# Performance work log

Measured on AMD Instinct MI355X. Metric: run time of the kernel, lower is better.

## Reference

```python
import math
import jax
import jax.numpy as jnp
from jax import lax
import numpy as np

D_MODEL = 1024
BATCH = 16
SEQ = 4096
DEPTH = 4

CTX_LEN = 256
GRID_W = 64
D_MIX = D_MODEL
GROUP_W = D_MIX // 4
H_A = 4
HKV_A = 2
G_A = H_A // HKV_A
DH_A = GROUP_W // H_A
WINDOW = 128
BLK = 128
HY_W = GROUP_W
HY_ORDER = 2
HY_SHORT = 3
HY_BANDS = 16
HY_EMB = 1 + 2 * HY_BANDS
HY_HID = 64
HY_TARGET = 1e-2
HY_FAST = 0.3
HY_SLOW = 1.5
H_C = 4
DH_C = GROUP_W // H_C
CHUNK_C = 64
H_D = 4
DH_D = GROUP_W // (2 * H_D)
N_EXPERTS = 16
EC_CAPACITY = 2
D_EXPERT = D_MODEL
ROPE_BASE = 10000.0
EPS = 1e-6
NEG = -1e30
IN_SPLITS = (H_A * DH_A, HKV_A * DH_A, HKV_A * DH_A,
             3 * HY_W,
             H_C * DH_C, H_C * DH_C, H_C * DH_C, H_C * DH_C,
             4 * H_C,
             2 * H_D * DH_D, 2 * H_D * DH_D, 2 * H_D * DH_D)
IN_WIDTH = sum(IN_SPLITS)


def _rms(x, g):
    xf = x.astype(jnp.float32)
    y = xf * lax.rsqrt(jnp.mean(xf * xf, axis=-1, keepdims=True) + EPS)
    return y.astype(x.dtype) * g.astype(x.dtype)


def _split_cols(p):
    return jnp.split(p, np.cumsum(IN_SPLITS)[:-1].tolist(), axis=-1)


def _axial_tables(T, dh):
    rows = T // GRID_W
    r = jnp.broadcast_to(jnp.arange(rows, dtype=jnp.float32)[:, None], (rows, GRID_W)).reshape(T)
    col = jnp.broadcast_to(jnp.arange(GRID_W, dtype=jnp.float32)[None, :], (rows, GRID_W)).reshape(T)
    nf = dh // 4
    inv = ROPE_BASE ** (-jnp.arange(nf, dtype=jnp.float32) / nf)
    ang = jnp.stack([r[:, None] * inv, col[:, None] * inv], axis=1)
    return jnp.cos(ang), jnp.sin(ang)


def _rope2d(x, cos, sin):
    nf = x.shape[-1] // 4
    xr = x.reshape(*x.shape[:-1], 2, 2, nf)
    bshape = (x.shape[1],) + (1,) * (x.ndim - 3) + (2, nf)
    c = cos.reshape(bshape).astype(x.dtype)
    s = sin.reshape(bshape).astype(x.dtype)
    a, b = xr[..., 0, :], xr[..., 1, :]
    return jnp.stack([a * c - b * s, b * c + a * s], axis=-2).reshape(x.shape)


def _sink_softmax(s, sink):
    m = jnp.maximum(jnp.max(s, axis=-1, keepdims=True), sink)
    p = jnp.exp(s - m)
    return p / (jnp.sum(p, axis=-1, keepdims=True) + jnp.exp(sink - m))


def _window_gqa(qc, kc, vc, ql, kl, vl, q_gain, k_gain, sink, cos, sin, ctx_out):
    B, T = ql.shape[:2]
    S = kc.shape[1]
    nb = T // BLK
    scale = DH_A ** -0.5
    sink_hg = sink.astype(jnp.float32).reshape(HKV_A, G_A, 1, 1)
    kc = _rms(kc.reshape(B, S, HKV_A, DH_A), k_gain)
    vc = vc.reshape(B, S, HKV_A, DH_A)
    ql = _rope2d(_rms(ql.reshape(B, T, H_A, DH_A), q_gain), cos, sin)
    kl = _rope2d(_rms(kl.reshape(B, T, HKV_A, DH_A), k_gain), cos, sin)
    qb = ql.reshape(B, nb, BLK, HKV_A, G_A, DH_A)

    def windows(t):
        tp = jnp.pad(t, ((0, 0), (BLK, BLK), (0, 0), (0, 0))).reshape(B, nb + 2, BLK, HKV_A, DH_A)
        return jnp.concatenate([tp[:, :-2], tp[:, 1:-1], tp[:, 2:]], axis=2)

    kw = windows(kl)
    vw = windows(vl.reshape(B, T, HKV_A, DH_A))
    kpos = jnp.arange(-BLK, T + BLK).reshape(nb + 2, BLK)
    kpos = jnp.concatenate([kpos[:-2], kpos[1:-1], kpos[2:]], axis=1)
    qpos = jnp.arange(T).reshape(nb, BLK)
    valid = ((jnp.abs(qpos[:, :, None] - kpos[:, None, :]) <= WINDOW)
             & (kpos >= 0)[:, None, :] & (kpos < T)[:, None, :])
    s_loc = jnp.einsum('bnqhgd,bnkhd->bnhgqk', qb, kw).astype(jnp.float32) * scale
    s_loc = jnp.where(valid[None, :, None, None], s_loc, NEG)
    s_ctx = jnp.einsum('bnqhgd,bkhd->bnhgqk', qb, kc).astype(jnp.float32) * scale
    p = _sink_softmax(jnp.concatenate([s_loc, s_ctx], axis=-1), sink_hg).astype(vl.dtype)
    nk = 3 * BLK
    ol = (jnp.einsum('bnhgqk,bnkhd->bnqhgd', p[..., :nk], vw)
          + jnp.einsum('bnhgqk,bkhd->bnqhgd', p[..., nk:], vc)).reshape(B, T, H_A * DH_A)
    oc = None
    if ctx_out:
        qcg = _rms(qc.reshape(B, S, H_A, DH_A), q_gain).reshape(B, S, HKV_A, G_A, DH_A)
        sc = jnp.einsum('bqhgd,bkhd->bhgqk', qcg, kc).astype(jnp.float32) * scale
        pc = _sink_softmax(sc, sink_hg).astype(vc.dtype)
        oc = jnp.einsum('bhgqk,bkhd->bqhgd', pc, vc).reshape(B, S, H_A * DH_A)
    return oc, ol


def _hyena_spectra(L, fw1, fb1, freq, fw2, fb2, fw3):
    f32 = jnp.float32
    t = jnp.linspace(0.0, 1.0, L, dtype=f32)[:, None]
    w = 2.0 * math.pi * jnp.arange(L, dtype=f32)[:, None] / L
    bands = jnp.linspace(1e-4, HY_BANDS - 1, HY_BANDS, dtype=f32)
    z = jnp.concatenate([t, jnp.cos(bands * w), -jnp.sin(bands * w)], axis=-1)
    fr = freq.astype(f32)
    h = jnp.sin(fr * (z @ fw1.astype(f32) + fb1.astype(f32)))
    h = jnp.sin(fr * (h @ fw2.astype(f32) + fb2.astype(f32)))
    h = (h @ fw3.astype(f32)).reshape(L, 2, HY_ORDER, HY_W)
    deltas = jnp.abs(jnp.linspace(math.log(HY_TARGET) / HY_SLOW, math.log(HY_TARGET) / HY_FAST, HY_W, dtype=f32))
    h = h * jnp.exp(-t * deltas)[:, None, None, :]
    two_sided = jnp.concatenate([h[:, 0], jnp.zeros((1, HY_ORDER, HY_W), f32), jnp.flip(h[1:, 1], axis=0)], axis=0)
    two_sided = two_sided * lax.rsqrt(jnp.sum(two_sided * two_sided, axis=0, keepdims=True) + EPS)
    return jnp.fft.rfft(two_sided, axis=0)


def _fftconv(z, spec, bias):
    L = z.shape[1]
    zf = z.astype(jnp.float32)
    y = jnp.fft.irfft(jnp.fft.rfft(zf, n=2 * L, axis=1) * spec, n=2 * L, axis=1)[:, :L]
    return (y + zf * bias.astype(jnp.float32)).astype(z.dtype)


def _hyena_mixer(uc, ul, conv_w, fw1, fb1, freq, fw2, fb2, fw3, bias, ctx_out):
    def run(u):
        L = u.shape[1]
        up = jnp.pad(u, ((0, 0), (1, 1), (0, 0)))
        u = conv_w[0] * up[:, 0:L] + conv_w[1] * up[:, 1:L + 1] + conv_w[2] * up[:, 2:L + 2]
        v, x1, x2 = jnp.split(u, 3, axis=-1)
        spec = _hyena_spectra(L, fw1, fb1, freq, fw2, fb2, fw3)
        z = v
        for n, gate in enumerate((x1, x2)):
            z = gate * _fftconv(z, spec[:, n], bias[n])
        return z
    return (run(uc) if ctx_out else None), run(ul)


def _mlstm_scan(q, k, v, ig, lf, state, emit):
    B, H, T, d = q.shape
    nc = T // CHUNK_C

    def chunks(t):
        return jnp.moveaxis(t.reshape(B, H, nc, CHUNK_C, *t.shape[3:]), 2, 0)

    tril = jnp.tril(jnp.ones((CHUNK_C, CHUNK_C), dtype=bool))

    def step(carry, xs):
        C, n, m = carry
        qc, kc, vc, ic, fc = xs
        b = jnp.cumsum(fc, axis=-1)
        g_end = b[..., -1:] - b + ic
        m_new = jnp.maximum(b[..., -1] + m, jnp.max(g_end, axis=-1))
        w_prev = jnp.exp(b[..., -1] + m - m_new)
        w_tok = jnp.exp(g_end - m_new[..., None])
        C_new = w_prev[..., None, None] * C + jnp.einsum('bhs,bhse,bhsk->bhek', w_tok, vc, kc)
        n_new = w_prev[..., None] * n + jnp.einsum('bhs,bhsk->bhk', w_tok, kc)
        if not emit:
            return (C_new, n_new, m_new), None
        logw = jnp.where(tril, b[..., :, None] - b[..., None, :] + ic[..., None, :], NEG)
        inter = b + m[..., None]
        m_t = jnp.maximum(inter, jnp.max(logw, axis=-1))
        w_in = jnp.exp(inter - m_t)
        s = jnp.einsum('bhtk,bhsk->bhts', qc, kc) * jnp.exp(logw - m_t[..., None])
        num = w_in[..., None] * jnp.einsum('bhek,bhtk->bhte', C, qc) + jnp.einsum('bhts,bhse->bhte', s, vc)
        den = w_in * jnp.einsum('bhk,bhtk->bht', n, qc) + jnp.sum(s, axis=-1)
        h = num / jnp.maximum(jnp.abs(den), jnp.exp(-m_t))[..., None]
        return (C_new, n_new, m_new), h

    carry, hs = lax.scan(step, state, tuple(chunks(t) for t in (q, k, v, ig, lf)))
    if not emit:
        return None, carry
    return jnp.moveaxis(hs, 0, 2).reshape(B, H, T, d), carry


def _mlstm_mixer(pc, pl, b_gate, norm_gain, ctx_out):
    f32 = jnp.float32

    def prep(q, k, v, g):
        B, L = q.shape[:2]

        def heads(t):
            return jnp.swapaxes(t.reshape(B, L, H_C, DH_C), 1, 2).astype(f32)

        gates = jnp.moveaxis(g.reshape(B, L, 4, H_C).astype(f32) + b_gate.astype(f32), 1, -1)
        return heads(q), heads(k) * DH_C ** -0.5, heads(v), gates

    qc, kc, vc, oc_pre, gc = pc
    ql, kl, vl, ol_pre, gl = pl
    Qc, Kc, Vc, Gc = prep(qc, kc, vc, gc)
    Ql, Kl, Vl, Gl = prep(ql, kl, vl, gl)
    B = ql.shape[0]
    s0 = (jnp.zeros((B, H_C, DH_C, DH_C), f32), jnp.zeros((B, H_C, DH_C), f32), jnp.zeros((B, H_C), f32))
    lsig = jax.nn.log_sigmoid

    def flip(t):
        return jnp.flip(t, axis=2)

    hcf, sf = _mlstm_scan(Qc, Kc, Vc, Gc[:, 0], lsig(Gc[:, 2]), s0, ctx_out)
    hlf, _ = _mlstm_scan(Ql, Kl, Vl, Gl[:, 0], lsig(Gl[:, 2]), sf, True)
    hcb, sb = _mlstm_scan(flip(Qc), flip(Kc), flip(Vc), flip(Gc[:, 1]), flip(lsig(Gc[:, 3])), s0, ctx_out)
    hlb, _ = _mlstm_scan(flip(Ql), flip(Kl), flip(Vl), flip(Gl[:, 1]), flip(lsig(Gl[:, 3])), sb, True)

    def out(h, o_pre):
        B_, L = o_pre.shape[:2]
        h = jnp.swapaxes(h, 1, 2)
        o = jax.nn.sigmoid(o_pre.reshape(B_, L, H_C, DH_C).astype(f32))
        return (o * _rms(h, norm_gain)).astype(o_pre.dtype).reshape(B_, L, H_C * DH_C)

    yl = out(hlf + flip(hlb), ol_pre)
    yc = out(hcf + flip(hcb), oc_pre) if ctx_out else None
    return yc, yl


def _diff_attn(qc, kc, vc, ql, kl, vl, q_gain, k_gain, lq1, lk1, lq2, lk2, sub_gain, lam_init, cos, sin, ctx_out):
    B, T = ql.shape[:2]
    S = kc.shape[1]
    nb = T // BLK
    scale = DH_D ** -0.5
    f32 = jnp.float32
    lam = (jnp.exp(jnp.sum(lq1.astype(f32) * lk1.astype(f32)))
           - jnp.exp(jnp.sum(lq2.astype(f32) * lk2.astype(f32))) + lam_init)
    kc = _rms(kc.reshape(B, S, H_D, 2, DH_D), k_gain)
    vc = vc.reshape(B, S, H_D, 2 * DH_D)
    ql = _rope2d(_rms(ql.reshape(B, T, H_D, 2, DH_D), q_gain), cos, sin)
    kl = _rope2d(_rms(kl.reshape(B, T, H_D, 2, DH_D), k_gain), cos, sin)
    k_all = jnp.concatenate([kl, kc], axis=1)
    v_all = jnp.concatenate([vl.reshape(B, T, H_D, 2 * DH_D), vc], axis=1)

    def attend(q, k, v):
        s = jnp.einsum('bqhcd,bkhcd->bhcqk', q, k).astype(f32) * scale
        p = jax.nn.softmax(s, axis=-1)
        a = (p[:, :, 0] - lam * p[:, :, 1]).astype(v.dtype)
        return jnp.einsum('bhqk,bkhe->bqhe', a, v)

    def post(o):
# ... rest of the reference not shown
```

## Files before the change

kernel.hip:

```cpp
#define DUPMASK 0
#include <hip/hip_runtime.h>
#include <stdint.h>
#include <stdio.h>

typedef unsigned short bf16_t;
typedef short bf16x8 __attribute__((ext_vector_type(8)));
typedef short s16x4 __attribute__((ext_vector_type(4)));
typedef float f32x4 __attribute__((ext_vector_type(4)));
typedef float f32x16 __attribute__((ext_vector_type(16)));
typedef unsigned u32x4 __attribute__((ext_vector_type(4)));
typedef unsigned u32x2 __attribute__((ext_vector_type(2)));
#define LAS __attribute__((address_space(3)))

#define NB 16
#define TL 4096
#define TCX 256
#define DM 1024
#define NROWL 65536
#define NROWC 4096
#define NROW 69632
#define PW 2304
#define INW 3088
#define NEXP 16
#define CAPL 512
// ... 576 lines not shown
          for (int i = 0; i < 4; ++i) nxt[i] = *(const float4*)(s2 + 256 * i + 4 * lane); }
        const float* mod = MOD + (size_t)(row < NROWL ? (row >> 12) : 16) * 6144 + (WHICH == 1 ? 0 : 3072);
        float ss = 0.f;
#pragma unroll
        for (int i = 0; i < 4; ++i) ss += cur[i].x * cur[i].x + cur[i].y * cur[i].y + cur[i].z * cur[i].z + cur[i].w * cur[i].w;
        ss = wave_sum(ss);
        const float inv = rsqrtf(ss * (1.0f / 1024.0f) + EPSF);
        float part[16];
#pragma unroll
        for (int j = 0; j < 16; ++j) part[j] = 0.f;
#pragma unroll
        for (int i = 0; i < 4; ++i) { const int k = 256 * i + 4 * lane;
            const float4 v = cur[i];
            const float4 g = *(const float4*)(gain + k), sh = *(const float4*)(mod + k), sc = *(const float4*)(mod + 1024 + k);
            float4 h; h.x = v.x * inv * g.x * (1.f + sc.x) + sh.x; h.y = v.y * inv * g.y * (1.f + sc.y) + sh.y; h.z = v.z * inv * g.z * (1.f + sc.z) + sh.z; h.w = v.w * inv * g.w * (1.f + sc.w) + sh.w;
            u32x2 w; w.x = pack_bf16(h.x, h.y); w.y = pack_bf16(h.z, h.w);
            *(u32x2*)(U + (size_t)row * DM + k) = w;
#pragma unroll
            for (int j = 0; j < 16; ++j) { const float4 wv = *(const float4*)(Wg + j * 1024 + k); part[j] += h.x * wv.x + h.y * wv.y + h.z * wv.z + h.w * wv.w; }
            asm volatile("" ::: "memory"); }
#pragma unroll
        for (int i = 0; i < 4; ++i) cur[i] = nxt[i];
        float v8[8], v4[4], v2[2], v1;
        { const bool up = (lane & 32) != 0;
#pragma unroll
          for (int j = 0; j < 8; ++j) { const float send = up ? part[j] : part[8 + j], keep = up ? part[8 + j] : part[j]; v8[j] = keep + __shfl_xor(send, 32); } }
        { const bool up = (lane & 16) != 0;
#pragma unroll
          for (int j = 0; j < 4; ++j) { const float send = up ? v8[j] : v8[4 + j], keep = up ? v8[4 + j] : v8[j]; v4[j] = keep + __shfl_xor(send, 16); } }
        { const bool up = (lane & 8) != 0;
#pragma unroll
          for (int j = 0; j < 2; ++j) { const float send = up ? v4[j] : v4[2 + j], keep = up ? v4[2 + j] : v4[j]; v2[j] = keep + __shfl_xor(send, 8); } }
        { const bool up = (lane & 4) != 0; const float send = up ? v2[0] : v2[1], keep = up ? v2[1] : v2[0]; v1 = keep + __shfl_xor(send, 4); }
        v1 += __shfl_xor(v1, 2); v1 += __shfl_xor(v1, 1);
        const int jx = ((lane >> 5) & 1) * 8 + ((lane >> 4) & 1) * 4 + ((lane >> 3) & 1) * 2 + ((lane >> 2) & 1);
        float val = v1;
        if (WHICH == 2) { const float mx = wave_max(v1); const float e = expf(v1 - mx); const float sum = wave_sum(e) * 0.25f; val = e / sum; }
        if ((lane & 3) == 0) outv[(size_t)row * 16 + jx] = val;
    }
    __syncthreads();
}

__device__ __forceinline__ void phase_prep(const Params& p, int l, unsigned char* smem) {
    unsigned char* ws = launder_ws(p.ws);
    const int tid = my_tid(), lane = tid & 63, wave = tid >> 6;
    float2* ropeA = (float2*)smem;
    float2* ropeD = ropeA + 64 * 16;
    for (int idx = tid; idx < 64 * 16; idx += NTHR) { const int pos = idx >> 4, f = idx & 15; const float inv = powf(10000.0f, -(float)f / 16.0f); float s, c; sincosf((float)pos * inv, &s, &c); ropeA[idx] = make_float2(c, s); }
    for (int idx = tid; idx < 64 * 8; idx += NTHR) { const int pos = idx >> 3, f = idx & 7; const float inv = powf(10000.0f, -(float)f / 8.0f); float s, c; sincosf((float)pos * inv, &s, &c); ropeD[idx] = make_float2(c, s); }
    __syncthreads();
    bf16_t* P = (bf16_t*)(ws + WS_P);
    const float* aqn = PIN(I_AQN) + l * 64; const float* akn = PIN(I_AKN) + l * 64;
    const float* dqn = PIN(I_DQN) + l * 32; const float* dkn = PIN(I_DKN) + l * 32;
    for (int row = blockIdx.x * 8 + wave; row < NROW; row += gridDim.x * 8) {
        const bool lat = row < NROWL; const int t = row & 4095; const int prow = t >> 6, pcol = t & 63;
        bf16_t* pr = P + (size_t)row * PW;
        {
            const int vec = min(lane >> 3, 5), ch = lane & 7; const bool act = lane < 48;
            bf16_t* ptr = pr + vec * 64 + ch * 8;
            const u32x4 raw = *(const u32x4*)ptr;
            float x[8]; x[0] = bflo(raw.x); x[1] = bfhi(raw.x); x[2] = bflo(raw.y); x[3] = bfhi(raw.y); x[4] = bflo(raw.z); x[5] = bfhi(raw.z); x[6] = bflo(raw.w); x[7] = bfhi(raw.w);
            float ss = 0.f;
#pragma unroll
            for (int i = 0; i < 8; ++i) ss += x[i] * x[i];
            ss += __shfl_xor(ss, 1); ss += __shfl_xor(ss, 2); ss += __shfl_xor(ss, 4);
            const float inv = rsqrtf(ss * (1.0f / 64.0f) + EPSF);
            const float* gn = (vec < 4 ? aqn : akn) + ch * 8;
            const float qs = vec < 4 ? 0.125f * LOG2E : 1.0f;
            const int axis = ch >> 2, half = (ch >> 1) & 1; const int pos = axis == 0 ? prow : pcol;
            float o[8];
#pragma unroll
            for (int i = 0; i < 8; ++i) { const float y = x[i] * inv * gn[i]; const float pr2 = __shfl_xor(y, 2);
                if (lat) { const float2 cs = ropeA[pos * 16 + 8 * (ch & 1) + i]; o[i] = (half == 0 ? y * cs.x - pr2 * cs.y : y * cs.x + pr2 * cs.y) * qs; } else o[i] = y * qs; }
            if (act) { u32x4 w; w.x = pack_bf16(o[0], o[1]); w.y = pack_bf16(o[2], o[3]); w.z = pack_bf16(o[4], o[5]); w.w = pack_bf16(o[6], o[7]); *(u32x4*)ptr = w; }
        }
        {
            const int vec = lane >> 2, ch = lane & 3;
            bf16_t* ptr = pr + 1536 + vec * 32 + ch * 8;
            const u32x4 raw = *(const u32x4*)ptr;
            float x[8]; x[0] = bflo(raw.x); x[1] = bfhi(raw.x); x[2] = bflo(raw.y); x[3] = bfhi(raw.y); x[4] = bflo(raw.z); x[5] = bfhi(raw.z); x[6] = bflo(raw.w); x[7] = bfhi(raw.w);
            float ss = 0.f;
#pragma unroll
            for (int i = 0; i < 8; ++i) ss += x[i] * x[i];
            ss += __shfl_xor(ss, 1); ss += __shfl_xor(ss, 2);
            const float inv = rsqrtf(ss * (1.0f / 32.0f) + EPSF);
            const float* gn = (vec < 8 ? dqn : dkn) + ch * 8;
            const float qs = vec < 8 ? 0.17677669529663687f * LOG2E : 1.0f;
            const int axis = ch >> 1, half = ch & 1; const int pos = axis == 0 ? prow : pcol;
            float o[8];
#pragma unroll
            for (int i = 0; i < 8; ++i) { const float y = x[i] * inv * gn[i]; const float pr2 = __shfl_xor(y, 1);
                if (lat) { const float2 cs = ropeD[pos * 8 + i]; o[i] = (half == 0 ? y * cs.x - pr2 * cs.y : y * cs.x + pr2 * cs.y) * qs; } else o[i] = y * qs; }
            u32x4 w; w.x = pack_bf16(o[0], o[1]); w.y = pack_bf16(o[2], o[3]); w.z = pack_bf16(o[4], o[5]); w.w = pack_bf16(o[6], o[7]); *(u32x4*)ptr = w;
        }
    }
    __syncthreads();
}
__device__ __forceinline__ int block_excl_scan(int v, int* sbuf  , int& total) {
    const int tid = my_tid(), lane = tid & 63, wave = tid >> 6;
    int inc = v;
#pragma unroll
    for (int o = 1; o < 64; o <<= 1) { const int n = __shfl_up(inc, o); if (lane >= o) inc += n; }
    __syncthreads();
    if (lane == 63) sbuf[wave] = inc;
    __syncthreads();
    int pre = 0, tot = 0;
#pragma unroll
    for (int w = 0; w < 8; ++w) { const int s = sbuf[w]; if (w < wave) pre += s; tot += s; }
    total = tot;
    return pre + inc - v;
}

__device__ __forceinline__ void phase_topk(const Params& p, unsigned char* smem) {
    unsigned char* ws = launder_ws(p.ws);
    const int tid = my_tid();
    unsigned* keys = (unsigned*)smem;
    int* hist = (int*)(keys + 4096);
    int* sb = hist + 256;
    int* ctl = sb + 16;
    const float* AFF = (const float*)(ws + WS_AFF);
    int* SROW = (int*)(ws + WS_SROW); float* SGATE = (float*)(ws + WS_SGATE); int* INV = (int*)(ws + WS_INV);
    for (int it = blockIdx.x; it < 512; it += gridDim.x) {
        const int kind = it >> 8, b = (it >> 4) & 15, e = it & 15;
        const int N = kind ? 256 : 4096, K = kind ? CAPC : CAPL;
        const int rowbase = kind ? NROWL + b * 256 : b * 4096;
        const int slotbase = e * SLOTS_E + (kind ? 8192 + b * CAPC : b * CAPL);
        for (int i = tid; i < N; i += NTHR) keys[i] = __float_as_uint(AFF[(size_t)(rowbase + i) * 16 + e]);
        unsigned prefix = 0, mask = 0; int need = K;
        for (int pass = 3; pass >= 0; --pass) {
            const int shift = 8 * pass;
            if (tid < 256) hist[tid] = 0;
            __syncthreads();
            for (int i = tid; i < N; i += NTHR) { const unsigned k = keys[i]; if ((k & mask) == prefix) atomicAdd(&hist[(k >> shift) & 255], 1); }
            __syncthreads();
            if (tid < 64) {
                const int b0 = 255 - 4 * tid; const int h0 = hist[b0], h1 = hist[b0 - 1], h2 = hist[b0 - 2], h3 = hist[b0 - 3];
                const int tot4 = h0 + h1 + h2 + h3; int inc = tot4;
#pragma unroll
                for (int o = 1; o < 64; o <<= 1) { const int n = __shfl_up(inc, o); if (tid >= o) inc += n; }
                const int exc = inc - tot4;
                const bool hit = (exc < need) && (inc >= need);
                if (hit) { int cum = exc, d = b0;
                    if (cum + h0 >= need) d = b0; else { cum += h0; if (cum + h1 >= need) d = b0 - 1; else { cum += h1; if (cum + h2 >= need) d = b0 - 2; else { cum += h2; d = b0 - 3; } } }
                    ctl[0] = d; ctl[1] = need - cum; } }
            __syncthreads();
            prefix |= (unsigned)ctl[0] << shift; mask |= 255u << shift; need = ctl[1];
            __syncthreads();
// ... 169 lines not shown
                        if (NC == 1) { if (msk) { const int d = qpos - (kpos + 32 * sub + CROW(r, lane)); if (d > 128 || d < -128) pv[r] = 0.f; } } }
#pragma unroll
                    for (int r = 0; r < 16; ++r) lsum[c] += pv[r];
#pragma unroll
                    for (int s = 0; s < 2; ++s)
#pragma unroll
                        for (int jj = 0; jj < 4; ++jj) pk[c][s][jj] = pg8::cvt_pk_bf16(pv[8 * s + 2 * jj], pv[8 * s + 2 * jj + 1]);
                }
#pragma unroll
                for (int s = 0; s < 2; ++s)
#pragma unroll
                    for (int dt = 0; dt < 2; ++dt) {
                        const s16x4 lo = tr_read(vb + (32 * sub + 16 * s) * FA_LD * 2 + 64 * dt), hi = tr_read(vb + (32 * sub + 16 * s + 8) * FA_LD * 2 + 64 * dt);
                        const bf16x8 a = __builtin_shufflevector(lo, hi, 0, 1, 2, 3, 4, 5, 6, 7);
#pragma unroll
                        for (int c = 0; c < NC; ++c) { u32x4 bw; bw.x = pk[c][s][0]; bw.y = pk[c][s][1]; bw.z = pk[c][s][2]; bw.w = pk[c][s][3];
                            O[c][dt] = __builtin_amdgcn_mfma_f32_32x32x16_bf16(a, __builtin_bit_cast(bf16x8, bw), O[c][dt], 0, 0, 0); }
                    }
            }
        }
        if (kt + 1 < ntot) { bf16_t* kd = Kb + (buf ^ 1) * 64 * FA_LD; bf16_t* vd = Vb + (buf ^ 1) * 64 * FA_LD;
            *(u32x4*)(kd + ldkey * FA_LD + ldch * 8) = kreg; *(u32x4*)(vd + ldkey * FA_LD + ldch * 8) = vreg; }
        __syncthreads();
    }
    float linv[NC];
#pragma unroll
    for (int c = 0; c < NC; ++c) { const float l = lsum[c] + __shfl_xor(lsum[c], 32); linv[c] = (NC == 1) ? 1.0f / (l + fast_exp2(it.sink2 - it.M2)) : 1.0f / l; }
    bf16_t* yp = Y + (size_t)(it.qrow0 + 32 * w + lq) * DM + it.ycol + 4 * h;
    if (NC == 1) {
#pragma unroll
        for (int dt = 0; dt < 2; ++dt)
#pragma unroll
            for (int g = 0; g < 4; ++g) { u32x2 wv; wv.x = pg8::cvt_pk_bf16(O[0][dt][4 * g] * linv[0], O[0][dt][4 * g + 1] * linv[0]); wv.y = pg8::cvt_pk_bf16(O[0][dt][4 * g + 2] * linv[0], O[0][dt][4 * g + 3] * linv[0]);
                *(u32x2*)(yp + 32 * dt + 8 * g) = wv; }
    } else {
        const float a1 = it.lam * linv[NC - 1];
        float ss = 0.f;
#pragma unroll
        for (int dt = 0; dt < 2; ++dt)
#pragma unroll
            for (int r = 0; r < 16; ++r) { const float v = O[0][dt][r] * linv[0] - a1 * O[NC - 1][dt][r]; O[0][dt][r] = v; ss += v * v; }
        ss += __shfl_xor(ss, 32);
        const float rinv = rsqrtf(ss * (1.0f / 64.0f) + EPSF) * it.postscale;
        const float* sg = it.subgain + 4 * h;
#pragma unroll
        for (int dt = 0; dt < 2; ++dt)
#pragma unroll
            for (int g = 0; g < 4; ++g) { const float4 gg = *(const float4*)(sg + 32 * dt + 8 * g);
                u32x2 wv; wv.x = pg8::cvt_pk_bf16(O[0][dt][4 * g] * rinv * gg.x, O[0][dt][4 * g + 1] * rinv * gg.y); wv.y = pg8::cvt_pk_bf16(O[0][dt][4 * g + 2] * rinv * gg.z, O[0][dt][4 * g + 3] * rinv * gg.w);
                *(u32x2*)(yp + 32 * dt + 8 * g) = wv; }
    }
}

__device__ __forceinline__ float max_abs_vec(const float* g, int n) { float m = 0.f; for (int i = 0; i < n; ++i) m = fmaxf(m, fabsf(g[i])); return m; }

__device__ __forceinline__ void phase_attnA(const Params& p, int l, unsigned char* smem) {
    unsigned char* ws = launder_ws(p.ws);
    const bf16_t* P = (const bf16_t*)(ws + WS_P); bf16_t* Y = (bf16_t*)(ws + WS_U);
    const float bound = 8.0f * LOG2E * 1.02f * max_abs_vec(PIN(I_AQN) + l * 64, 64) * max_abs_vec(PIN(I_AKN) + l * 64, 64);
    for (int x = blockIdx.x; x < 1088; x += gridDim.x) {
        AttnItem it; it.subgain = nullptr; it.lam = 0.f; it.postscale = 1.f;
        int b, h, n;
        if (x < 1024) { b = x >> 6; h = (x >> 4) & 3; n = x & 15;
            const int lo = max(0, 256 * n - 128), hi = min(TL, 256 * n + 384);
            it.qrow0 = b * TL + 256 * n; it.qpos0 = 256 * n; it.nt0 = (hi - lo) >> 6; it.krow0 = b * TL + lo; it.kpos0 = lo; it.masked = 1; }
        else { const int y = x - 1024; b = y >> 2; h = y & 3;
            it.qrow0 = NROWL + b * TCX; it.qpos0 = 0; it.nt0 = 0; it.krow0 = 0; it.kpos0 = 0; it.masked = 0; }
        it.nt1 = 4; it.krow1 = NROWL + b * TCX;
        it.qcol = h * 64; it.kcol = 256 + (h >> 1) * 64; it.vcol = 384 + (h >> 1) * 64; it.ycol = h * 64;
        it.sink2 = PIN(I_ASINK)[l * 4 + h] * LOG2E; it.M2 = fmaxf(bound, it.sink2);
        fattn_item<1>(P, Y, it, smem);
    }
}
__device__ __forceinline__ void phase_attnD(const Params& p, int l, unsigned char* smem) {
    unsigned char* ws = launder_ws(p.ws);
    const bf16_t* P = (const bf16_t*)(ws + WS_P); bf16_t* Y = (bf16_t*)(ws + WS_U);
    const float bound = 5.656854249f * LOG2E * 1.02f * max_abs_vec(PIN(I_DQN) + l * 32, 32) * max_abs_vec(PIN(I_DKN) + l * 32, 32);
    float d1 = 0.f, d2 = 0.f;
    for (int i = 0; i < 32; ++i) { d1 += PIN(I_LQ1)[l * 32 + i] * PIN(I_LK1)[l * 32 + i]; d2 += PIN(I_LQ2)[l * 32 + i] * PIN(I_LK2)[l * 32 + i]; }
    const float lam_init = 0.8f - 0.6f * expf(-0.3f * (float)l);
    const float lam = expf(d1) - expf(d2) + lam_init;
    for (int x = blockIdx.x; x < 1088; x += gridDim.x) {
        AttnItem it; it.subgain = PIN(I_DSUB) + l * 64; it.lam = lam; it.postscale = 1.0f - lam_init; it.sink2 = 0.f; it.M2 = bound;
        int b, h, n;
        if (x < 1024) { b = x >> 6; h = (x >> 4) & 3; n = x & 15;
            it.qrow0 = b * TL + 256 * n; it.qpos0 = 0; it.nt0 = 64; it.krow0 = b * TL; it.kpos0 = 0; it.masked = 0; }
        else { const int y = x - 1024; b = y >> 2; h = y & 3;
            it.qrow0 = NROWL + b * TCX; it.qpos0 = 0; it.nt0 = 0; it.krow0 = 0; it.kpos0 = 0; it.masked = 0; }
        it.nt1 = 4; it.krow1 = NROWL + b * TCX;
        it.qcol = 1536 + h * 64; it.kcol = 1792 + h * 64; it.vcol = 2048 + h * 64; it.ycol = 768 + h * 64;
        fattn_item<2>(P, Y, it, smem);
    }
}

#define HY_ZROWS 4160
#define HY_FLEN 8256
#define HY_OFF_F (HY_ZROWS * 32)
#define HY_OFF_MISC (HY_OFF_F + HY_FLEN * 2)

__device__ __forceinline__ void hy_kloop(const LAS unsigned char* zs, const LAS bf16_t* fs, int w, int lane, f32x4 (&acc)[4][8]) {
    const int i = lane & 15, q = lane >> 4, qq = (lane & 15) >> 2, pp = lane & 3;
    const LAS bf16_t* ap = fs + (4096 - 512 * w + 8 * q - 8 * i);
    const LAS unsigned char* bp = zs + (8 * q + qq) * 32 + pp * 8;
    for (int ks = 0; ks < 129; ++ks) {
        bf16x8 a[4];
#pragma unroll
        for (int m = 0; m < 4; ++m) a[m] = *(const LAS bf16x8*)(ap + 32 * ks - 128 * m);
#pragma unroll
        for (int r = 0; r < 8; ++r) {
            const s16x4 lo = tr_read(bp + (32 * ks + r) * 32), hi = tr_read(bp + (32 * ks + r) * 32 + 128);
            const bf16x8 b = __builtin_shufflevector(lo, hi, 0, 1, 2, 3, 4, 5, 6, 7);
#pragma unroll
            for (int m = 0; m < 4; ++m) acc[m][r] = __builtin_amdgcn_mfma_f32_16x16x32_bf16(a[m], b, acc[m][r], 0, 0, 0);
        }
    }
}
__device__ __forceinline__ float hy_sconv(const bf16_t* u, int t, int T, float c0, float c1, float c2) {
    const int tm = t > 0 ? t - 1 : 0, tp = t < T - 1 ? t + 1 : T - 1;
    const float um = bf2f(u[tm]), u0 = bf2f(u[t]), up = bf2f(u[tp]);
    return (t > 0 ? c0 : 0.f) * um + c1 * u0 + (t < T - 1 ? c2 : 0.f) * up;
}
__device__ __forceinline__ void hy_gate8(const bf16_t* ub  , int t0, float c0, float c1, float c2, float (&g)[8]) {
    const u32x4 raw = *(const u32x4*)ub; const float hl = bf2f(ub[-1]), hr = bf2f(ub[8]);
    float x[10];
    x[0] = t0 > 0 ? hl : 0.f; x[9] = t0 + 8 < 4096 ? hr : 0.f;
    x[1] = bflo(raw.x); x[2] = bfhi(raw.x); x[3] = bflo(raw.y); x[4] = bfhi(raw.y); x[5] = bflo(raw.z); x[6] = bfhi(raw.z); x[7] = bflo(raw.w); x[8] = bfhi(raw.w);
#pragma unroll
    for (int e = 0; e < 8; ++e) g[e] = c0 * x[e] + c1 * x[e + 1] + c2 * x[e + 2];
}
__device__ __forceinline__ float block_sum(float v, float* red  ) {
    v = wave_sum(v);
    __syncthreads();
    if ((my_tid() & 63) == 0) red[my_tid() >> 6] = v;
    __syncthreads();
    float s = 0.f;
#pragma unroll
    for (int w = 0; w < 8; ++w) s += red[w];
    return s;
}

__device__ __forceinline__ void phase_hyena(const Params& p, int l, unsigned char* smem) {
    unsigned char* ws = launder_ws(p.ws);
    const int tid = my_tid(), lane = tid & 63, w = tid >> 6;
    LAS unsigned char* lds = (LAS unsigned char*)smem;
    bf16_t* Zs = (bf16_t*)smem; bf16_t* Fs = (bf16_t*)(smem + HY_OFF_F);
    float* fw3c = (float*)(smem + HY_OFF_MISC);
    float* red = fw3c + 256;
    float* HT = (float*)smem;
    const bf16_t* UT = (const bf16_t*)(ws + WS_UT);
    bf16_t* YT = (bf16_t*)(ws + WS_YT);
    const float* H2L = (const float*)(ws + WS_HID2L); const float* H2C = (const float*)(ws + WS_HID2C);
    const float* fw3 = PIN(I_FW3) + (size_t)l * 64 * 1024;
    const float* cw = PIN(I_HYCONV) + (size_t)l * 3 * 768;
    const float da = logf(1e-2f) / 1.5f, db = logf(1e-2f) / 0.3f;
    for (int c = blockIdx.x; c < 256; c += gridDim.x) {
        bf16_t* FB = (bf16_t*)(ws + WS_FBUF) + (size_t)c * HY_FLEN;
        const float delta = fabsf(da + (float)c * ((db - da) / 255.0f));
        const float bias0 = PIN(I_HYBIAS)[l * 512 + c], bias1 = PIN(I_HYBIAS)[l * 512 + 256 + c];
        __syncthreads();
        if (tid < 256) fw3c[tid] = fw3[(size_t)(tid & 63) * 1024 + (tid >> 6) * 256 + c];
        __syncthreads();
        float ss0 = 0.f, ss1 = 0.f;
        for (int lag = tid; lag < 4096; lag += NTHR) {
            const float4* hr = (const float4*)(H2L + (size_t)lag * 64);
            float a0 = 0.f, a1 = 0.f, a2 = 0.f, a3 = 0.f;
#pragma unroll
            for (int k4 = 0; k4 < 16; ++k4) { const float4 h = hr[k4];
                a0 += h.x * fw3c[4 * k4] + h.y * fw3c[4 * k4 + 1] + h.z * fw3c[4 * k4 + 2] + h.w * fw3c[4 * k4 + 3];
                a1 += h.x * fw3c[64 + 4 * k4] + h.y * fw3c[64 + 4 * k4 + 1] + h.z * fw3c[64 + 4 * k4 + 2] + h.w * fw3c[64 + 4 * k4 + 3];
                a2 += h.x * fw3c[128 + 4 * k4] + h.y * fw3c[128 + 4 * k4 + 1] + h.z * fw3c[128 + 4 * k4 + 2] + h.w * fw3c[128 + 4 * k4 + 3];
                a3 += h.x * fw3c[192 + 4 * k4] + h.y * fw3c[192 + 4 * k4 + 1] + h.z * fw3c[192 + 4 * k4 + 2] + h.w * fw3c[192 + 4 * k4 + 3]; }
            const float dec = expf(-((float)lag / 4095.0f) * delta);
            a0 *= dec; a1 *= dec; a2 *= dec; a3 *= dec;
            HT[lag] = a0; HT[4096 + lag] = a1; HT[8192 + lag] = a2; HT[12288 + lag] = a3;
            ss0 += a0 * a0 + (lag >= 1 ? a2 * a2 : 0.f); ss1 += a1 * a1 + (lag >= 1 ? a3 * a3 : 0.f);
        }
        ss0 = block_sum(ss0, red); ss1 = block_sum(ss1, red);
        const float n0 = rsqrtf(ss0 + EPSF), n1 = rsqrtf(ss1 + EPSF);
        for (int x = tid; x < HY_FLEN; x += NTHR) { const int d = 4128 - x; float f0 = 0.f, f1 = 0.f;
            if (d >= 0 && d <= 4095) { f0 = HT[d] * n0; f1 = HT[4096 + d] * n1; } else if (d < 0 && d >= -4095) { f0 = HT[8192 - d] * n0; f1 = HT[12288 - d] * n1; }
            Fs[x] = f2bf(f0); FB[x] = f2bf(f1); }
        __syncthreads();
        for (int idx = tid; idx < 1024; idx += NTHR) { const int rr = idx >> 4; Zs[(rr < 32 ? rr : 4096 + rr) * 16 + (idx & 15)] = 0; }
        { const bf16_t* u = UT + (size_t)c * NROW; const float v0 = cw[c], v1 = cw[768 + c], v2 = cw[1536 + c];
#pragma unroll 2
          for (int idx = tid; idx < 8192; idx += NTHR) { const int b = idx >> 9, t0 = (idx & 511) * 8;
              float g[8]; hy_gate8(u + b * 4096 + t0, t0, v0, v1, v2, g);
#pragma unroll
              for (int i = 0; i < 8; ++i) Zs[(t0 + i + 32) * 16 + b] = f2bf(g[i]); } }
        __syncthreads();
        f32x4 acc[4][8];
#pragma unroll
        for (int m = 0; m < 4; ++m)
#pragma unroll
            for (int r = 0; r < 8; ++r) acc[m][r] = (f32x4){0.f, 0.f, 0.f, 0.f};
        hy_kloop(lds, (const LAS bf16_t*)(lds + HY_OFF_F), w, lane, acc);
        { int lo = lane, wo = w; asm volatile("" : "+v"(lo), "+v"(wo));
          const float g0 = cw[256 + c], g1 = cw[768 + 256 + c], g2 = cw[1536 + 256 + c];
          const int tb0 = 512 * wo + 32 * (lo >> 4);
          const bf16_t* u1 = UT + (size_t)(256 + c) * NROW + (lo & 15) * 4096 + tb0;
          const bf16_t* zp = Zs + (tb0 + 32) * 16 + (lo & 15);
#pragma unroll
          for (int m = 0; m < 4; ++m)
#pragma unroll
              for (int j = 0; j < 4; ++j) { float g[8]; hy_gate8(u1 + 128 * m + 8 * j, tb0 + 128 * m + 8 * j, g0, g1, g2, g);
#pragma unroll
                  for (int r = 0; r < 8; ++r) { const float z = bf2f(zp[(128 * m + r + 8 * j) * 16]); acc[m][r][j] = g[r] * (acc[m][r][j] + bias0 * z); }
                  asm volatile("" ::: "memory"); } }
        __syncthreads();
        { int lo = lane, wo = w; asm volatile("" : "+v"(lo), "+v"(wo));
          bf16_t* zp = Zs + (512 * wo + 32 * (lo >> 4) + 32) * 16 + (lo & 15);
#pragma unroll
          for (int m = 0; m < 4; ++m)
#pragma unroll
              for (int r = 0; r < 8; ++r) {
#pragma unroll
                  for (int j = 0; j < 4; ++j) zp[(128 * m + r + 8 * j) * 16] = f2bf(acc[m][r][j]);
                  asm volatile("" ::: "memory"); } }
        for (int x = tid; x < HY_FLEN / 8; x += NTHR) ((u32x4*)Fs)[x] = ((const u32x4*)FB)[x];
        __syncthreads();
#pragma unroll
        for (int m = 0; m < 4; ++m)
#pragma unroll
            for (int r = 0; r < 8; ++r) acc[m][r] = (f32x4){0.f, 0.f, 0.f, 0.f};
        hy_kloop(lds, (const LAS bf16_t*)(lds + HY_OFF_F), w, lane, acc);
        { int lo = lane, wo = w; asm volatile("" : "+v"(lo), "+v"(wo));
          const float e0 = cw[512 + c], e1 = cw[768 + 512 + c], e2 = cw[1536 + 512 + c];
          const int tb0 = 512 * wo + 32 * (lo >> 4);
          const bf16_t* u2 = UT + (size_t)(512 + c) * NROW + (lo & 15) * 4096 + tb0;
          bf16_t* yo = YT + (size_t)c * NROW + (lo & 15) * 4096 + tb0;
          const bf16_t* zp = Zs + (tb0 + 32) * 16 + (lo & 15);
#pragma unroll
          for (int m = 0; m < 4; ++m)
#pragma unroll
              for (int j = 0; j < 4; ++j) { float g[8]; hy_gate8(u2 + 128 * m + 8 * j, tb0 + 128 * m + 8 * j, e0, e1, e2, g);
#pragma unroll
                  for (int r = 0; r < 8; ++r) { const float z1 = bf2f(zp[(128 * m + r + 8 * j) * 16]); g[r] = g[r] * (acc[m][r][j] + bias1 * z1); }
                  u32x4 o; o.x = pack_bf16(g[0], g[1]); o.y = pack_bf16(g[2], g[3]); o.z = pack_bf16(g[4], g[5]); o.w = pack_bf16(g[6], g[7]);
                  *(u32x4*)(yo + 128 * m + 8 * j) = o;
                  asm volatile("" ::: "memory"); } }
        __syncthreads();
        {   float* HTc = (float*)smem;
            const float v0 = cw[c], v1 = cw[768 + c], v2 = cw[1536 + c], g0 = cw[256 + c], g1 = cw[768 + 256 + c], g2 = cw[1536 + 256 + c], e0 = cw[512 + c], e1 = cw[768 + 512 + c], e2 = cw[1536 + 512 + c];
            float* Zc = HTc + 1024;
            float* Z1c = Zc + 4096;
            float t0 = 0.f, t1 = 0.f;
            if (tid < 256) { const int lag = tid; const float* hr = H2C + (size_t)lag * 64; float a0 = 0.f, a1 = 0.f, a2 = 0.f, a3 = 0.f;
                for (int k = 0; k < 64; ++k) { const float h = hr[k]; a0 += h * fw3c[k]; a1 += h * fw3c[64 + k]; a2 += h * fw3c[128 + k]; a3 += h * fw3c[192 + k]; }
                const float dec = expf(-((float)lag / 255.0f) * delta);
                a0 *= dec; a1 *= dec; a2 *= dec; a3 *= dec;
                HTc[lag] = a0; HTc[256 + lag] = a1; HTc[512 + lag] = a2; HTc[768 + lag] = a3;
                t0 = a0 * a0 + (lag >= 1 ? a2 * a2 : 0.f); t1 = a1 * a1 + (lag >= 1 ? a3 * a3 : 0.f); }
            t0 = block_sum(t0, red); t1 = block_sum(t1, red);
            const float m0 = rsqrtf(t0 + EPSF), m1 = rsqrtf(t1 + EPSF);
            const bf16_t* uc = UT + (size_t)c * NROW + NROWL;
            for (int idx = tid; idx < 4096; idx += NTHR) { const int b = idx >> 8, t = idx & 255; Zc[idx] = hy_sconv(uc + b * 256, t, 256, v0, v1, v2); }
            __syncthreads();
            const bf16_t* u1c = UT + (size_t)(256 + c) * NROW + NROWL; const bf16_t* u2c = UT + (size_t)(512 + c) * NROW + NROWL;
            for (int idx = tid; idx < 4096; idx += NTHR) { const int b = idx >> 8, t = idx & 255; float y = 0.f;
                for (int s = 0; s < 256; ++s) { const int d = t - s; const float h = d >= 0 ? HTc[d] : HTc[512 - d]; y += h * Zc[b * 256 + s]; }
                y = y * m0 + bias0 * Zc[idx];
                Z1c[idx] = hy_sconv(u1c + b * 256, t, 256, g0, g1, g2) * y; }
            __syncthreads();
            for (int idx = tid; idx < 4096; idx += NTHR) { const int b = idx >> 8, t = idx & 255; float y = 0.f;
                for (int s = 0; s < 256; ++s) { const int d = t - s; const float h = d >= 0 ? HTc[256 + d] : HTc[768 - d]; y += h * Z1c[b * 256 + s]; }
                y = y * m1 + bias1 * Z1c[idx];
                YT[(size_t)c * NROW + NROWL + idx] = f2bf(hy_sconv(u2c + b * 256, t, 256, e0, e1, e2) * y); }
            __syncthreads();
        }
    }
}

__device__ __forceinline__ void phase_hy_transpose(const Params& p, unsigned char* smem) {
    unsigned char* ws = launder_ws(p.ws);
    const bf16_t* YT = (const bf16_t*)(ws + WS_YT); bf16_t* Y = (bf16_t*)(ws + WS_U);
    bf16_t* tile = (bf16_t*)smem;
    const int tid = my_tid();
    const int ntile = 4 * (NROW / 64);
    for (int it = blockIdx.x; it < ntile; it += gridDim.x) {
        const int ct = it & 3, rt = it >> 2;
        __syncthreads();
        { const int ch = tid >> 3, seg = tid & 7;
          const u32x4 v = *(const u32x4*)(YT + (size_t)(ct * 64 + ch) * NROW + rt * 64 + seg * 8);
          unsigned* d = (unsigned*)(tile + ch * 66 + seg * 8); d[0] = v.x; d[1] = v.y; d[2] = v.z; d[3] = v.w; }
        __syncthreads();
        { const int r = tid >> 3, seg = tid & 7;
          unsigned wv[4];
#pragma unroll
          for (int k = 0; k < 4; ++k) wv[k] = (unsigned)tile[(seg * 8 + 2 * k) * 66 + r] | ((unsigned)tile[(seg * 8 + 2 * k + 1) * 66 + r] << 16);
          u32x4 o; o.x = wv[0]; o.y = wv[1]; o.z = wv[2]; o.w = wv[3];
          *(u32x4*)(Y + (size_t)(rt * 64 + r) * DM + 256 + ct * 64 + seg * 8) = o; }
    }
    __syncthreads();
}
#define ML_ITEMS 4352
__device__ __forceinline__ void ml_decode(int it, int& b, int& head, int& tc, int& tok0, int& jf, int& jb) {
    b = it / 272; const int r = it - b * 272; head = r / 68; tc = r - head * 68;
    tok0 = tc < 4 ? NROWL + b * TCX + 64 * tc : b * TL + 64 * (tc - 4);
    jf = tc; jb = tc < 4 ? 3 - tc : 71 - tc;
}

__device__ __forceinline__ void phase_ml_local(const Params& p, int l, unsigned char* smem) {
    unsigned char* ws = launder_ws(p.ws);
    const int tid = my_tid(), lane = tid & 63, w = tid >> 6;
    bf16_t* Kt = (bf16_t*)smem;
    bf16_t* VwF = Kt + 64 * 72;
    bf16_t* VwB = VwF + 64 * 72;
    float* Vs = (float*)(VwB + 64 * 72);
    float* vec = Vs + 64 * 65;
    float* igf = vec, *igb = vec + 64, *lff = vec + 128, *lfb = vec + 192, *wf = vec + 256, *wb = vec + 320, *scal = vec + 384;
    const bf16_t* P = (const bf16_t*)(ws + WS_P);
    const float* GT = (const float*)(ws + WS_GATES);
    float* MLA = (float*)(ws + WS_MLA); float* MLS = (float*)(ws + WS_MLS);
    const float* bg = PIN(I_BGATE) + l * 16;
    for (int it = blockIdx.x; it < ML_ITEMS; it += gridDim.x) {
        int b, head, tc, tok0, jf, jb; ml_decode(it, b, head, tc, tok0, jf, jb);
        __syncthreads();
        { const int s = tid >> 3, ch = tid & 7;
          const bf16_t* pr = P + (size_t)(tok0 + s) * PW + head * 64 + ch * 8;
          const u32x4 kv = *(const u32x4*)(pr + 768), vv = *(const u32x4*)(pr + 1024);
// ... 253 lines not shown
```

Baseline: 15.63 ms.

## Add pipelined no-max differential-attention kernel, prefetch prep rows, restructure context Hyena conv

Adds a specialised differential-attention item kernel that skips the running-max rescale when a bound on the logits (from the norm gains) stays small. It keeps a 4-slot LDS ring for K/V tiles with register prefetch and software-pipelines the QK and PV MFMAs across sub-tiles. The prep phase now prefetches the next row's Q/K vectors into registers. The context Hyena long convolution moves Z to a time-major layout so each thread accumulates 8 batches per lag with float4 LDS reads, instead of one output per thread. The unrolled path depends on the runtime bound check and adds register pressure.

```diff
diff --git a/kernel.hip b/kernel.hip
--- a/kernel.hip
+++ b/kernel.hip
@@ -652,13 +652,19 @@
     bf16_t* P = (bf16_t*)(ws + WS_P);
     const float* aqn = PIN(I_AQN) + l * 64; const float* akn = PIN(I_AKN) + l * 64;
     const float* dqn = PIN(I_DQN) + l * 32; const float* dkn = PIN(I_DKN) + l * 32;
-    for (int row = blockIdx.x * 8 + wave; row < NROW; row += gridDim.x * 8) {
+    const int rstride = gridDim.x * 8;
+    const int vecA = min(lane >> 3, 5), chA = lane & 7, vecD = lane >> 2, chD = lane & 3;
+    u32x4 rawA, rawD;
+    { const int row = blockIdx.x * 8 + wave; const bf16_t* pr = P + (size_t)row * PW; rawA = *(const u32x4*)(pr + vecA * 64 + chA * 8); rawD = *(const u32x4*)(pr + 1536 + vecD * 32 + chD * 8); }
+    for (int row = blockIdx.x * 8 + wave; row < NROW; row += rstride) {
         const bool lat = row < NROWL; const int t = row & 4095; const int prow = t >> 6, pcol = t & 63;
         bf16_t* pr = P + (size_t)row * PW;
+        u32x4 nxtA, nxtD;
+        { const int r2 = row + rstride < NROW ? row + rstride : row; const bf16_t* p2 = P + (size_t)r2 * PW; nxtA = *(const u32x4*)(p2 + vecA * 64 + chA * 8); nxtD = *(const u32x4*)(p2 + 1536 + vecD * 32 + chD * 8); }
         {
-            const int vec = min(lane >> 3, 5), ch = lane & 7; const bool act = lane < 48;
+            const int vec = vecA, ch = chA; const bool act = lane < 48;
             bf16_t* ptr = pr + vec * 64 + ch * 8;
-            const u32x4 raw = *(const u32x4*)ptr;
+            const u32x4 raw = rawA;
             float x[8]; x[0] = bflo(raw.x); x[1] = bfhi(raw.x); x[2] = bflo(raw.y); x[3] = bfhi(raw.y); x[4] = bflo(raw.z); x[5] = bfhi(raw.z); x[6] = bflo(raw.w); x[7] = bfhi(raw.w);
             float ss = 0.f;
 #pragma unroll
@@ -675,9 +681,9 @@
             if (act) { u32x4 w; w.x = pack_bf16(o[0], o[1]); w.y = pack_bf16(o[2], o[3]); w.z = pack_bf16(o[4], o[5]); w.w = pack_bf16(o[6], o[7]); *(u32x4*)ptr = w; }
         }
         {
-            const int vec = lane >> 2, ch = lane & 3;
+            const int vec = vecD, ch = chD;
             bf16_t* ptr = pr + 1536 + vec * 32 + ch * 8;
-            const u32x4 raw = *(const u32x4*)ptr;
+            const u32x4 raw = rawD;
             float x[8]; x[0] = bflo(raw.x); x[1] = bfhi(raw.x); x[2] = bflo(raw.y); x[3] = bfhi(raw.y); x[4] = bflo(raw.z); x[5] = bfhi(raw.z); x[6] = bflo(raw.w); x[7] = bfhi(raw.w);
             float ss = 0.f;
 #pragma unroll
@@ -693,6 +699,7 @@
                 if (lat) { const float2 cs = ropeD[pos * 8 + i]; o[i] = (half == 0 ? y * cs.x - pr2 * cs.y : y * cs.x + pr2 * cs.y) * qs; } else o[i] = y * qs; }
             u32x4 w; w.x = pack_bf16(o[0], o[1]); w.y = pack_bf16(o[2], o[3]); w.z = pack_bf16(o[4], o[5]); w.w = pack_bf16(o[6], o[7]); *(u32x4*)ptr = w;
         }
+        rawA = nxtA; rawD = nxtD;
     }
     __syncthreads();
 }
@@ -968,6 +975,129 @@
     }
 }
 
+
+#define FD_RING 4
+__device__ __forceinline__ void fattn_d_item(const bf16_t* __restrict__ P, bf16_t* __restrict__ Y, const AttnItem& it, unsigned char* smem) {
+    const int tid = my_tid(), lane = tid & 63, w = tid >> 6, h = lane >> 5, lq = lane & 31;
+    bf16_t* ring = (bf16_t*)smem;
+    const LAS unsigned char* rlds = (const LAS unsigned char*)smem;
+    constexpr int TB = 64 * FA_LD * 2;
+    bf16x8 qf[2][2];
+    { const bf16_t* qp = P + (size_t)(it.qrow0 + 32 * w + lq) * PW + it.qcol + 8 * h;
+#pragma unroll
+      for (int c = 0; c < 2; ++c)
+#pragma unroll
+          for (int s = 0; s < 2; ++s) qf[c][s] = *(const bf16x8*)(qp + 32 * c + 16 * s); }
+    f32x16 O[2][2]; float lsum[2] = {0.f, 0.f};
+#pragma unroll
+    for (int c = 0; c < 2; ++c)
+#pragma unroll
+        for (int dt = 0; dt < 2; ++dt)
+#pragma unroll
+            for (int r = 0; r < 16; ++r) O[c][dt][r] = 0.f;
+    const int ntot = it.nt0 + it.nt1;
+    const int ldkey = tid >> 3, ldch = tid & 7;
+    const int vlane = ((4 * h + ((lane & 15) >> 2)) * FA_LD + 16 * ((lane >> 4) & 1) + 4 * (lane & 3)) * 2;
+    const int klane = (lq * FA_LD + 8 * h) * 2;
+#define FD_TROW(k) ((k) < it.nt0 ? it.krow0 + 64 * (k) : it.krow1 + 64 * ((k) - it.nt0))
+#define FD_GLOAD(k) do { const bf16_t* kp_ = P + (size_t)(FD_TROW(k) + ldkey) * PW; kreg = *(const u32x4*)(kp_ + it.kcol + ldch * 8); vreg = *(const u32x4*)(kp_ + it.vcol + ldch * 8); } while (0)
+#define FD_LSTORE(k) do { bf16_t* d_ = ring + (size_t)((k) & (FD_RING - 1)) * 2 * 64 * FA_LD + ldkey * FA_LD + ldch * 8; *(u32x4*)d_ = kreg; *(u32x4*)(d_ + 64 * FA_LD) = vreg; } while (0)
+    u32x4 kreg, vreg;
+    __syncthreads();
+    FD_GLOAD(0); FD_LSTORE(0);
+    if (ntot > 1) { FD_GLOAD(1); FD_LSTORE(1); }
+    __syncthreads();
+    f32x16 zero16;
+#pragma unroll
+    for (int r = 0; r < 16; ++r) zero16[r] = 0.f;
+    f32x16 S;
+    { const LAS unsigned char* kb = rlds + klane;
+      S = __builtin_amdgcn_mfma_f32_32x32x16_bf16(*(const LAS bf16x8*)(kb), qf[0][0], zero16, 0, 0, 0);
+      S = __builtin_amdgcn_mfma_f32_32x32x16_bf16(*(const LAS bf16x8*)(kb + 32), qf[0][1], S, 0, 0, 0); }
+    unsigned pkp[2][4];
+#pragma unroll
+    for (int s = 0; s < 2; ++s)
+#pragma unroll
+        for (int j = 0; j < 4; ++j) pkp[s][j] = 0u;
+    for (int kt = 0; kt < ntot; ++kt) {
+        if (kt + 2 < ntot) FD_GLOAD(kt + 2);
+        const LAS unsigned char* cb = rlds + (size_t)(kt & (FD_RING - 1)) * 2 * TB;
+        const LAS unsigned char* nb = rlds + (size_t)((kt + 1) & (FD_RING - 1)) * 2 * TB;
+        const LAS unsigned char* pb = rlds + (size_t)((kt + FD_RING - 1) & (FD_RING - 1)) * 2 * TB;
+#pragma unroll
+        for (int u = 0; u < 4; ++u) {
+            const int c = u & 1;
+            const int nsub = ((u + 1) & 3) >> 1, nc = (u + 1) & 1;
+            const int psub = ((u + 3) & 3) >> 1, pc = (u + 3) & 1;
+            const LAS unsigned char* ka = ((u < 3) ? cb : nb) + klane + (32 * nsub) * FA_LD * 2 + 64 * nc;
+            const LAS unsigned char* va = ((u > 0) ? cb : pb) + TB + vlane + (32 * psub) * FA_LD * 2;
+            const bf16x8 kf0 = *(const LAS bf16x8*)(ka), kf1 = *(const LAS bf16x8*)(ka + 32);
+            bf16x8 vf[2][2];
+#pragma unroll
+            for (int s = 0; s < 2; ++s)
+#pragma unroll
+                for (int dt = 0; dt < 2; ++dt) { const s16x4 lo = tr_read(va + (16 * s) * FA_LD * 2 + 64 * dt), hi = tr_read(va + (16 * s + 8) * FA_LD * 2 + 64 * dt);
+                    vf[s][dt] = __builtin_shufflevector(lo, hi, 0, 1, 2, 3, 4, 5, 6, 7); }
+            __builtin_amdgcn_sched_barrier(0);
+            unsigned pkc[2][4];
+#pragma unroll
+            for (int s = 0; s < 2; ++s) {
+                float pv[8];
+#pragma unroll
+                for (int j = 0; j < 8; ++j) { pv[j] = fast_exp2(S[8 * s + j]); lsum[c] += pv[j]; }
+#pragma unroll
+                for (int jj = 0; jj < 4; ++jj) pkc[s][jj] = pg8::cvt_pk_bf16(pv[2 * jj], pv[2 * jj + 1]);
+            }
+            __builtin_amdgcn_sched_barrier(0);
+            if ((u < 3) || (kt + 1 < ntot)) {
+                S = __builtin_amdgcn_mfma_f32_32x32x16_bf16(kf0, qf[nc][0], zero16, 0, 0, 0);
+                S = __builtin_amdgcn_mfma_f32_32x32x16_bf16(kf1, qf[nc][1], S, 0, 0, 0); }
+            if ((u > 0) || (kt > 0)) {
+#pragma unroll
+                for (int s = 0; s < 2; ++s) { u32x4 bw; bw.x = pkp[s][0]; bw.y = pkp[s][1]; bw.z = pkp[s][2]; bw.w = pkp[s][3];
+#pragma unroll
+                    for (int dt = 0; dt < 2; ++dt) O[pc][dt] = __builtin_amdgcn_mfma_f32_32x32x16_bf16(vf[s][dt], __builtin_bit_cast(bf16x8, bw), O[pc][dt], 0, 0, 0); } }
+            __builtin_amdgcn_sched_barrier(0);
+#pragma unroll
+            for (int s = 0; s < 2; ++s)
+#pragma unroll
+                for (int j = 0; j < 4; ++j) pkp[s][j] = pkc[s][j];
+        }
+        if (kt + 2 < ntot) FD_LSTORE(kt + 2);
+        __syncthreads();
+    }
+    { const LAS unsigned char* va = rlds + (size_t)((ntot - 1) & (FD_RING - 1)) * 2 * TB + TB + vlane + 32 * FA_LD * 2;
+#pragma unroll
+      for (int s = 0; s < 2; ++s) { u32x4 bw; bw.x = pkp[s][0]; bw.y = pkp[s][1]; bw.z = pkp[s][2]; bw.w = pkp[s][3];
+#pragma unroll
+          for (int dt = 0; dt < 2; ++dt) {
+              const s16x4 lo = tr_read(va + (16 * s) * FA_LD * 2 + 64 * dt), hi = tr_read(va + (16 * s + 8) * FA_LD * 2 + 64 * dt);
+              const bf16x8 a = __builtin_shufflevector(lo, hi, 0, 1, 2, 3, 4, 5, 6, 7);
+              O[1][dt] = __builtin_amdgcn_mfma_f32_32x32x16_bf16(a, __builtin_bit_cast(bf16x8, bw), O[1][dt], 0, 0, 0); } } }
+#undef FD_TROW
+#undef FD_GLOAD
+#undef FD_LSTORE
+    float linv[2];
+#pragma unroll
+    for (int c = 0; c < 2; ++c) { const float l = lsum[c] + __shfl_xor(lsum[c], 32); linv[c] = 1.0f / l; }
+    bf16_t* yp = Y + (size_t)(it.qrow0 + 32 * w + lq) * DM + it.ycol + 4 * h;
+    const float a1 = it.lam * linv[1];
+    float ss = 0.f;
+#pragma unroll
+    for (int dt = 0; dt < 2; ++dt)
+#pragma unroll
+        for (int r = 0; r < 16; ++r) { const float v = O[0][dt][r] * linv[0] - a1 * O[1][dt][r]; O[0][dt][r] = v; ss += v * v; }
+    ss += __shfl_xor(ss, 32);
+    const float rinv = rsqrtf(ss * (1.0f / 64.0f) + EPSF) * it.postscale;
+    const float* sg = it.subgain + 4 * h;
+#pragma unroll
+    for (int dt = 0; dt < 2; ++dt)
+#pragma unroll
+        for (int g = 0; g < 4; ++g) { const float4 gg = *(const float4*)(sg + 32 * dt + 8 * g);
+            u32x2 wv; wv.x = pg8::cvt_pk_bf16(O[0][dt][4 * g] * rinv * gg.x, O[0][dt][4 * g + 1] * rinv * gg.y); wv.y = pg8::cvt_pk_bf16(O[0][dt][4 * g + 2] * rinv * gg.z, O[0][dt][4 * g + 3] * rinv * gg.w);
+            *(u32x2*)(yp + 32 * dt + 8 * g) = wv; }
+}
+
 __device__ __forceinline__ float max_abs_vec(const float* g, int n) { float m = 0.f; for (int i = 0; i < n; ++i) m = fmaxf(m, fabsf(g[i])); return m; }
 
 __device__ __forceinline__ void phase_attnA(const Params& p, int l, unsigned char* smem) {
@@ -1005,7 +1135,7 @@
             it.qrow0 = NROWL + b * TCX; it.qpos0 = 0; it.nt0 = 0; it.krow0 = 0; it.kpos0 = 0; it.masked = 0; }
         it.nt1 = 4; it.krow1 = NROWL + b * TCX;
         it.qcol = 1536 + h * 64; it.kcol = 1792 + h * 64; it.vcol = 2048 + h * 64; it.ycol = 768 + h * 64;
-        fattn_item<2>(P, Y, it, smem);
+        if (bound < 100.0f) fattn_d_item(P, Y, it, smem); else fattn_item<2>(P, Y, it, smem);
     }
 }
 
@@ -1057,7 +1187,6 @@
 
 __device__ __forceinline__ void phase_hyena(const Params& p, int l, unsigned char* smem) {
     unsigned char* ws = launder_ws(p.ws);
-    const int tid = my_tid(), lane = tid & 63, w = tid >> 6;
     LAS unsigned char* lds = (LAS unsigned char*)smem;
     bf16_t* Zs = (bf16_t*)smem; bf16_t* Fs = (bf16_t*)(smem + HY_OFF_F);
     float* fw3c = (float*)(smem + HY_OFF_MISC);
@@ -1070,6 +1199,7 @@
     const float* cw = PIN(I_HYCONV) + (size_t)l * 3 * 768;
     const float da = logf(1e-2f) / 1.5f, db = logf(1e-2f) / 0.3f;
     for (int c = blockIdx.x; c < 256; c += gridDim.x) {
+        const int tid = my_tid(), lane = tid & 63, w = tid >> 6;
         bf16_t* FB = (bf16_t*)(ws + WS_FBUF) + (size_t)c * HY_FLEN;
         const float delta = fabsf(da + (float)c * ((db - da) / 255.0f));
         const float bias0 = PIN(I_HYBIAS)[l * 512 + c], bias1 = PIN(I_HYBIAS)[l * 512 + 256 + c];
@@ -1077,6 +1207,7 @@
         if (tid < 256) fw3c[tid] = fw3[(size_t)(tid & 63) * 1024 + (tid >> 6) * 256 + c];
         __syncthreads();
         float ss0 = 0.f, ss1 = 0.f;
+#pragma unroll 1
         for (int lag = tid; lag < 4096; lag += NTHR) {
             const float4* hr = (const float4*)(H2L + (size_t)lag * 64);
             float a0 = 0.f, a1 = 0.f, a2 = 0.f, a3 = 0.f;
@@ -1093,6 +1224,7 @@
         }
         ss0 = block_sum(ss0, red); ss1 = block_sum(ss1, red);
         const float n0 = rsqrtf(ss0 + EPSF), n1 = rsqrtf(ss1 + EPSF);
+#pragma unroll 1
         for (int x = tid; x < HY_FLEN; x += NTHR) { const int d = 4128 - x; float f0 = 0.f, f1 = 0.f;
             if (d >= 0 && d <= 4095) { f0 = HT[d] * n0; f1 = HT[4096 + d] * n1; } else if (d < 0 && d >= -4095) { f0 = HT[8192 - d] * n0; f1 = HT[12288 - d] * n1; }
             Fs[x] = f2bf(f0); FB[x] = f2bf(f1); }
@@ -1170,18 +1302,29 @@
             t0 = block_sum(t0, red); t1 = block_sum(t1, red);
             const float m0 = rsqrtf(t0 + EPSF), m1 = rsqrtf(t1 + EPSF);
             const bf16_t* uc = UT + (size_t)c * NROW + NROWL;
-            for (int idx = tid; idx < 4096; idx += NTHR) { const int b = idx >> 8, t = idx & 255; Zc[idx] = hy_sconv(uc + b * 256, t, 256, v0, v1, v2); }
+#pragma unroll 1
+            for (int idx = tid; idx < 4096; idx += NTHR) { const int b = idx >> 8, t = idx & 255; Zc[t * 16 + b] = hy_sconv(uc + b * 256, t, 256, v0, v1, v2); }
             __syncthreads();
             const bf16_t* u1c = UT + (size_t)(256 + c) * NROW + NROWL; const bf16_t* u2c = UT + (size_t)(512 + c) * NROW + NROWL;
-            for (int idx = tid; idx < 4096; idx += NTHR) { const int b = idx >> 8, t = idx & 255; float y = 0.f;
-                for (int s = 0; s < 256; ++s) { const int d = t - s; const float h = d >= 0 ? HTc[d] : HTc[512 - d]; y += h * Zc[b * 256 + s]; }
-                y = y * m0 + bias0 * Zc[idx];
-                Z1c[idx] = hy_sconv(u1c + b * 256, t, 256, g0, g1, g2) * y; }
+            const int tq = tid & 255, bh = tid >> 8;
+            float y[8];
+#pragma unroll
+            for (int i = 0; i < 8; ++i) y[i] = 0.f;
+#pragma unroll 2
+            for (int s2 = 0; s2 < 256; ++s2) { const int d = tq - s2; const float h = d >= 0 ? HTc[d] : HTc[512 - d];
+                const float4 za = *(const float4*)(Zc + s2 * 16 + 8 * bh), zb = *(const float4*)(Zc + s2 * 16 + 8 * bh + 4);
+                y[0] += h * za.x; y[1] += h * za.y; y[2] += h * za.z; y[3] += h * za.w; y[4] += h * zb.x; y[5] += h * zb.y; y[6] += h * zb.z; y[7] += h * zb.w; }
+#pragma unroll
+            for (int i = 0; i < 8; ++i) { const int b = 8 * bh + i; const float yy = y[i] * m0 + bias0 * Zc[tq * 16 + b];
+                Z1c[tq * 16 + b] = hy_sconv(u1c + b * 256, tq, 256, g0, g1, g2) * yy; y[i] = 0.f; }
             __syncthreads();
-            for (int idx = tid; idx < 4096; idx += NTHR) { const int b = idx >> 8, t = idx & 255; float y = 0.f;
-                for (int s = 0; s < 256; ++s) { const int d = t - s; const float h = d >= 0 ? HTc[256 + d] : HTc[768 - d]; y += h * Z1c[b * 256 + s]; }
-                y = y * m1 + bias1 * Z1c[idx];
-                YT[(size_t)c * NROW + NROWL + idx] = f2bf(hy_sconv(u2c + b * 256, t, 256, e0, e1, e2) * y); }
+#pragma unroll 2
+            for (int s2 = 0; s2 < 256; ++s2) { const int d = tq - s2; const float h = d >= 0 ? HTc[256 + d] : HTc[768 - d];
+                const float4 za = *(const float4*)(Z1c + s2 * 16 + 8 * bh), zb = *(const float4*)(Z1c + s2 * 16 + 8 * bh + 4);
+                y[0] += h * za.x; y[1] += h * za.y; y[2] += h * za.z; y[3] += h * za.w; y[4] += h * zb.x; y[5] += h * zb.y; y[6] += h * zb.z; y[7] += h * zb.w; }
+#pragma unroll
+            for (int i = 0; i < 8; ++i) { const int b = 8 * bh + i; const float yy = y[i] * m1 + bias1 * Z1c[tq * 16 + b];
+                YT[(size_t)c * NROW + NROWL + b * 256 + tq] = f2bf(hy_sconv(u2c + b * 256, tq, 256, e0, e1, e2) * yy); }
             __syncthreads();
         }
     }
```

Result: faster. 14.76 ms (-5.6%).
